# Kernel optimization log

Hardware: AMD Instinct MI355X
Metric: run time of the kernel (lower is better)

## Reference

```python
import jax, jax.numpy as jnp
from jax import lax

D_MODEL = 1024
BATCH = 4
SEQ = 8192
DEPTH = 2

N_EVEN = (DEPTH + 1) // 2
N_ODD = DEPTH // 2
D_FF = 2816
EPS = 1e-6
ROPE_THETA = 500000.0
HEAD_DIM = 64
ROT_DIM = HEAD_DIM // 4
Q_BLOCK = 128
NEG = -1e30
BIG = 1e30

LRU_WIDTH = D_MODEL // 2
LRU_BLOCKS = 8
LRU_BLOCK_DIM = LRU_WIDTH // LRU_BLOCKS
CONV_WIDTH = 4
LRU_C = 8.0
MOBA_HEADS = (D_MODEL // 2) // HEAD_DIM
MOBA_WIDTH = MOBA_HEADS * HEAD_DIM
MOBA_BLOCK = 256
MOBA_TOPK = 3
IN0_WIDTH = 2 * LRU_WIDTH + 3 * MOBA_WIDTH
MIX0_WIDTH = LRU_WIDTH + MOBA_WIDTH

NSA_HEADS = D_MODEL // HEAD_DIM
NSA_KV_GROUPS = 2
NSA_HPG = NSA_HEADS // NSA_KV_GROUPS
CMP_LEN = 32
CMP_STRIDE = 16
SEL_BLOCK = 64
SEL_TOPK = 16
WINDOW = 512
CMP_HIDDEN = 128
NSA_QD = NSA_HEADS * HEAD_DIM
NSA_KVD = NSA_KV_GROUPS * HEAD_DIM
IN1_WIDTH = NSA_QD + 6 * NSA_KVD + 3 * NSA_HEADS
MIX1_WIDTH = NSA_QD


def rmsnorm(x, g):
    xf = x.astype(jnp.float32)
    y = xf * lax.rsqrt(jnp.mean(xf * xf, axis=-1, keepdims=True) + EPS)
    return (y * g.astype(jnp.float32)).astype(x.dtype)


def modulate(h, shift, scale):
    return h * (1.0 + scale[:, None, :]) + shift[:, None, :]


def swiglu(h, w1, w2):
    a, b = jnp.split(h @ w1, 2, axis=-1)
    return (jax.nn.silu(a) * b) @ w2


def rope_partial(x, pos):
    half = ROT_DIM // 2
    freqs = ROPE_THETA ** (-jnp.arange(half, dtype=jnp.float32) * 2.0 / ROT_DIM)
    ang = pos[:, None] * freqs[None, :]
    cos = jnp.cos(ang).astype(x.dtype)
    sin = jnp.sin(ang).astype(x.dtype)
    x1 = x[..., :half]
    x2 = x[..., half:ROT_DIM]
    return jnp.concatenate([x1 * cos - x2 * sin, x2 * cos + x1 * sin, x[..., ROT_DIM:]], axis=-1)


def masked_softmax(logits, mask):
    p = jax.nn.softmax(jnp.where(mask, logits, NEG), axis=-1)
    return jnp.where(mask, p, 0.0)


def causal_depthwise_conv(x, w, b):
    y = lax.conv_general_dilated(x, w[:, None, :], window_strides=(1,),
                                 padding=((CONV_WIDTH - 1, 0),),
                                 dimension_numbers=('NWC', 'WIO', 'NWC'),
                                 feature_group_count=x.shape[-1])
    return y + b


def rg_lru(x, wa, ba, wx, bx, lam):
    B, S, C = x.shape
    xb = x.reshape(B, S, LRU_BLOCKS, LRU_BLOCK_DIM)
    r = jax.nn.sigmoid(jnp.einsum('bsni,nij->bsnj', xb, wa) + ba).reshape(B, S, C)
    i = jax.nn.sigmoid(jnp.einsum('bsni,nij->bsnj', xb, wx) + bx).reshape(B, S, C)
    log_a = -LRU_C * r.astype(jnp.float32) * jax.nn.softplus(-lam.astype(jnp.float32))
    a = jnp.exp(log_a)
    mult = jnp.sqrt(-jnp.expm1(2.0 * log_a))
    bterm = mult * (i * x).astype(jnp.float32)

    def combine(left, right):
        a_l, b_l = left
        a_r, b_r = right
        return a_l * a_r, a_r * b_l + b_r

    _, h = lax.associative_scan(combine, (a, bterm), axis=1)
    return h.astype(x.dtype)


def moba_attention(q, k, v):
    B, H, S, dh = q.shape
    scale = dh ** -0.5
    nb = -(-S // MOBA_BLOCK)
    pad = nb * MOBA_BLOCK - S
    kp = jnp.pad(k, ((0, 0), (0, 0), (0, pad), (0, 0))).reshape(B, H, nb, MOBA_BLOCK, dh)
    vp = jnp.pad(v, ((0, 0), (0, 0), (0, pad), (0, 0))).reshape(B, H, nb, MOBA_BLOCK, dh)
    centroid = jnp.mean(kp.astype(jnp.float32), axis=3)
    t = jnp.arange(S)
    qblk = t // MOBA_BLOCK
    gate = jnp.einsum('bhsd,bhnd->bhsn', q.astype(jnp.float32), centroid)
    past = jnp.arange(nb)[None, :] < qblk[:, None]
    gate = jnp.where(past, gate, -jnp.inf)
    _, top_idx = lax.top_k(gate, min(MOBA_TOPK, nb))
    own = jnp.broadcast_to(qblk[:, None], (B, H, S, 1)).astype(top_idx.dtype)
    sel_idx = jnp.concatenate([top_idx, own], axis=-1)
    sel_valid = jnp.concatenate([top_idx < qblk[:, None], jnp.ones((B, H, S, 1), bool)], axis=-1)

    nq = S // Q_BLOCK

    def to_blocks(a):
        return jnp.moveaxis(a.reshape(B, H, nq, Q_BLOCK, *a.shape[3:]), 2, 0)

    b_ix = jnp.arange(B)[:, None, None, None]
    h_ix = jnp.arange(H)[None, :, None, None]
    offs = jnp.arange(MOBA_BLOCK)

    def step(args):
        qb, idx, valid, t0 = args
        kg = kp[b_ix, h_ix, idx]
        vg = vp[b_ix, h_ix, idx]
        s = jnp.einsum('bhqd,bhqnkd->bhqnk', qb, kg).astype(jnp.float32) * scale
        tq = t0 + jnp.arange(Q_BLOCK)
        kpos = idx[..., None] * MOBA_BLOCK + offs
        mask = valid[..., None] & (kpos <= tq[:, None, None])
        p = masked_softmax(s.reshape(B, H, Q_BLOCK, -1), mask.reshape(B, H, Q_BLOCK, -1)).reshape(s.shape)
        return jnp.einsum('bhqnk,bhqnkd->bhqd', p.astype(v.dtype), vg)

    out = lax.map(step, (to_blocks(q), to_blocks(sel_idx), to_blocks(sel_valid), jnp.arange(nq) * Q_BLOCK))
    return jnp.moveaxis(out, 0, 2).reshape(B, H, S, dh)


def mixer_lru_moba(h, in_w, conv_w, conv_b, wa, ba, wx, bx, lam, out_w, pos):
    B, S, _ = h.shape
    u = h @ in_w
    o1 = LRU_WIDTH
    o2 = 2 * LRU_WIDTH
    x_lru, g_lru, q, k, v = jnp.split(u, [o1, o2, o2 + MOBA_WIDTH, o2 + 2 * MOBA_WIDTH], axis=-1)
    xc = causal_depthwise_conv(x_lru, conv_w, conv_b)
    y_lru = rg_lru(xc, wa, ba, wx, bx, lam) * jax.nn.gelu(g_lru)

    def heads(a):
        return a.reshape(B, S, MOBA_HEADS, HEAD_DIM).transpose(0, 2, 1, 3)

    q = rope_partial(heads(q), pos)
    k = rope_partial(heads(k), pos)
    y_att = moba_attention(q, k, heads(v)).transpose(0, 2, 1, 3).reshape(B, S, MOBA_WIDTH)
    return jnp.concatenate([y_lru, y_att], axis=-1) @ out_w


def compress(kv, pos_emb, w1, w2):
    B, G, S, dh = kv.shape
    c = kv.reshape(B, G, S // CMP_STRIDE, CMP_STRIDE, dh)
    blocks = jnp.concatenate([c[:, :, :-1], c[:, :, 1:]], axis=3)
    nc = blocks.shape[2]
    blocks = (blocks + pos_emb).reshape(B, G, nc, CMP_LEN * dh)
    return jax.nn.gelu(blocks @ w1) @ w2


def mixer_nsa(h, in_w, cmp_pos, cmp_w1, cmp_w2, out_w, pos):
    B, S, _ = h.shape
    G, R, dh = NSA_KV_GROUPS, NSA_HPG, HEAD_DIM
    scale = dh ** -0.5
    u = h @ in_w
    cuts = [NSA_QD + i * NSA_KVD for i in range(7)]
    q, kc, vc, ks, vs, kw, vw, gl = jnp.split(u, cuts, axis=-1)
    q = q.reshape(B, S, G, R, dh).transpose(0, 2, 3, 1, 4)

    def kvh(a):
        return a.reshape(B, S, G, dh).transpose(0, 2, 1, 3)

    q_rope = rope_partial(q, pos)
    kcmp = compress(kvh(kc), cmp_pos[0], cmp_w1[0], cmp_w2[0])
    vcmp = compress(kvh(vc), cmp_pos[1], cmp_w1[1], cmp_w2[1])
    nc = kcmp.shape[2]
    ns = S // SEL_BLOCK
    ks_blocks = rope_partial(kvh(ks), pos).reshape(B, G, ns, SEL_BLOCK, dh)
    vs_blocks = kvh(vs).reshape(B, G, ns, SEL_BLOCK, dh)
    kw_pad = jnp.pad(rope_partial(kvh(kw), pos), ((0, 0), (0, 0), (WINDOW, 0), (0, 0)))
    vw_pad = jnp.pad(kvh(vw), ((0, 0), (0, 0), (WINDOW, 0), (0, 0)))
    gates = jax.nn.sigmoid(gl).reshape(B, S, NSA_HEADS, 3)

    cmp_end = jnp.arange(nc) * CMP_STRIDE + CMP_LEN - 1
    ci = jnp.arange(nc)[:, None] * CMP_STRIDE
    sj = jnp.arange(ns)[None, :] * SEL_BLOCK
    overlap = jnp.clip(jnp.minimum(ci + CMP_LEN, sj + SEL_BLOCK) - jnp.maximum(ci, sj), 0, None).astype(jnp.float32) / CMP_LEN
    n_sel = min(SEL_TOPK, ns)
    b_ix = jnp.arange(B)[:, None, None, None]
    g_ix = jnp.arange(G)[None, :, None, None]
    offs = jnp.arange(SEL_BLOCK)
    jn = jnp.arange(ns)
    nq = S // Q_BLOCK

    def to_blocks(a):
        return jnp.moveaxis(a.reshape(B, G, R, nq, Q_BLOCK, dh), 3, 0)

    def step(args):
        qn, qr, t0 = args
        tq = t0 + jnp.arange(Q_BLOCK)
        s_c = jnp.einsum('bgrqd,bgcd->bgrqc', qn, kcmp).astype(jnp.float32) * scale
        p_c = masked_softmax(s_c, cmp_end[None, :] <= tq[:, None])
        o_c = jnp.einsum('bgrqc,bgcd->bgrqd', p_c.astype(vcmp.dtype), vcmp)
        imp = jnp.einsum('bgrqc,cn->bgqn', p_c, overlap)
        blk_t = tq // SEL_BLOCK
        forced = (jn[None, :] == 0) | (jn[None, :] == blk_t[:, None]) | (jn[None, :] == blk_t[:, None] - 1)
        imp = jnp.where(forced, BIG, imp)
        imp = jnp.where(jn[None, :] <= blk_t[:, None], imp, -jnp.inf)
        _, idx = lax.top_k(imp, n_sel)
        kg = ks_blocks[b_ix, g_ix, idx]
        vg = vs_blocks[b_ix, g_ix, idx]
        s_s = jnp.einsum('bgrqd,bgqnkd->bgrqnk', qr, kg).astype(jnp.float32) * scale
        kpos = idx[..., None] * SEL_BLOCK + offs
        m_s = (kpos <= tq[:, None, None])[:, :, None]
        p_s = masked_softmax(s_s.reshape(B, G, R, Q_BLOCK, -1), m_s.reshape(B, G, 1, Q_BLOCK, -1)).reshape(s_s.shape)
        o_s = jnp.einsum('bgrqnk,bgqnkd->bgrqd', p_s.astype(vg.dtype), vg)
        kwb = lax.dynamic_slice_in_dim(kw_pad, t0, Q_BLOCK + WINDOW, axis=2)
        vwb = lax.dynamic_slice_in_dim(vw_pad, t0, Q_BLOCK + WINDOW, axis=2)
        s_w = jnp.einsum('bgrqd,bgkd->bgrqk', qr, kwb).astype(jnp.float32) * scale
        kpos_w = t0 - WINDOW + jnp.arange(Q_BLOCK + WINDOW)
        diff = tq[:, None] - kpos_w[None, :]
        m_w = (diff >= 0) & (diff < WINDOW) & (kpos_w[None, :] >= 0)
        p_w = masked_softmax(s_w, m_w)
        o_w = jnp.einsum('bgrqk,bgkd->bgrqd', p_w.astype(vwb.dtype), vwb)
        return jnp.stack([o_c, o_s, o_w], axis=-2)

    out = lax.map(step, (to_blocks(q), to_blocks(q_rope), jnp.arange(nq) * Q_BLOCK))
    out = out.transpose(1, 0, 4, 2, 3, 5, 6).reshape(B, S, NSA_HEADS, 3, dh)
    y = jnp.einsum('bshc,bshcd->bshd', gates, out).reshape(B, S, MIX1_WIDTH)
    return y @ out_w


def setup_inputs(seed: int = 0) -> dict:
    key = jax.random.key(seed)
    ks = jax.random.split(key, 24)
    f32 = jnp.float32
    D = D_MODEL

# ... rest of the reference not shown
```

## Files before the change

### kernel.hip

```cpp
#include <hip/hip_runtime.h>
#include <hip/hip_cooperative_groups.h>
#include <stdint.h>
#include <stdio.h>
#include <string.h>
namespace cg = cooperative_groups;

typedef unsigned short u16;
typedef __attribute__((ext_vector_type(8))) short bf16x8;
typedef __attribute__((ext_vector_type(4))) short s16x4;
typedef __attribute__((ext_vector_type(4))) float f32x4;
typedef __attribute__((ext_vector_type(16))) float f32x16;
typedef __attribute__((ext_vector_type(4))) int i32x4;
typedef __attribute__((ext_vector_type(4))) unsigned u32x4;
typedef __attribute__((ext_vector_type(2))) unsigned u32x2;

#define DI __device__ __forceinline__
#define MFMA32(a, b, c) __builtin_amdgcn_mfma_f32_32x32x16_bf16((a), (b), (c), 0, 0, 0)
#define MFMA16(a, b, c) __builtin_amdgcn_mfma_f32_16x16x32_bf16((a), (b), (c), 0, 0, 0)

constexpr int NB = 4, SEQ = 8192, DM = 1024, NT = NB * SEQ, DFF = 2816;
constexpr int IN0 = 2560, IN1 = 1840, IN1P = 2048;
constexpr int NTHR = 512;
constexpr int NJOBS = 32;

struct TJob { const float* src; u16* dst; int K, N, ldn, perm, tile0, ntn; };

struct Params {
  const float *x, *c, *mod_w, *mod_b, *norm_g, *ffn_w1, *ffn_w2, *mix0_in_w, *conv_w, *conv_b, *wa, *ba, *wx, *bx, *lam,
      *mix0_out_w, *mix1_in_w, *cmp_pos, *cmp_w1, *cmp_w2, *mix1_out_w, *fng;
  float* out;
  u16 *wt1, *wt2, *wtin0, *wtout0, *wtin1, *wtout1, *wtcmp, *wat;
  float *mod, *rope, *cvec, *cent, *lrusum, *pq;
  u16 *h, *big, *vt, *kcmp, *vcmpT;
  unsigned *mcnt, *mlist, *ctr, *xcnt, *lbar;
  u16* part;
  TJob jobs[NJOBS];
  int njobs, ntr_tiles;
};

typedef const __attribute__((address_space(4))) Params* PP;
DI PP launder_p(PP p) { asm volatile("" : "+s"(p)); return p; }

typedef __attribute__((ext_vector_type(2))) float f32x2_;
typedef __attribute__((ext_vector_type(2))) __bf16 bf16x2_;
DI uint32_t pack2(float a, float b) {
  f32x2_ v = {a, b};
  return __builtin_bit_cast(uint32_t, __builtin_convertvector(v, bf16x2_));
}
DI u16 f2bf(float f) { return (u16)(pack2(f, 0.f) & 0xffffu); }
DI float bf2f(u16 h) { return __uint_as_float(((uint32_t)h) << 16); }
DI float bflo(uint32_t w) { return __uint_as_float(w << 16); }
DI float bfhi(uint32_t w) { return __uint_as_float(w & 0xffff0000u); }

DI void wt16(u16* p, u16 v) { *p = v; }
DI void wt32u(unsigned* p, unsigned v) { *p = v; }
DI void wt32f(float* p, float v) { *p = v; }
DI void wt64(void* p, u32x2 v) { *(u32x2*)p = v; }
DI void wt128(void* p, u32x4 v) { *(u32x4*)p = v; }
DI bf16x8 pack8(float a0, float a1, float a2, float a3, float a4, float a5, float a6, float a7) {
  u32x4 p;
  asm volatile("v_cvt_pk_bf16_f32 %0, %4, %5\n\tv_cvt_pk_bf16_f32 %1, %6, %7\n\tv_cvt_pk_bf16_f32 %2, %8, %9\n\tv_cvt_pk_bf16_f32 %3, %10, %11\n\ts_nop 1"
               : "=&v"(p[0]), "=&v"(p[1]), "=&v"(p[2]), "=&v"(p[3])
               : "v"(a0), "v"(a1), "v"(a2), "v"(a3), "v"(a4), "v"(a5), "v"(a6), "v"(a7));
  return __builtin_bit_cast(bf16x8, p);
}
DI int launder(int v) { asm volatile("" : "+v"(v)); return v; }
DI int lane_id_() { int l = __builtin_amdgcn_mbcnt_hi(-1, __builtin_amdgcn_mbcnt_lo(-1, 0)); asm volatile("" : "+v"(l)); return l; }
DI int grab_begin(int ws, unsigned* ctr) {
  int v = 0;
  if (ws == 0 && lane_id_() == 0) v = (int)atomicAdd(ctr, 1u);
  return v;
}
DI int grab_end(int ws, int v, char* shm) {
  int* slot = (int*)(shm + 150016);
  __syncthreads();
  if (ws == 0 && lane_id_() == 0) *slot = v;
  __syncthreads();
  return *slot;
}
DI int grab(int ws, unsigned* ctr, char* shm) { return grab_end(ws, grab_begin(ws, ctr), shm); }
DI int mytid(int ws) { return launder(ws * 64 + lane_id_()); }
template <int M> DI int shxi(int v) {
  if (M < 32) return __builtin_amdgcn_ds_swizzle(v, (M << 10) | 0x1f);
  auto r = __builtin_amdgcn_permlane32_swap((unsigned)v, (unsigned)v, false, false);
  return (int)(r[0] ^ r[1] ^ (unsigned)v);
}
DI float sum8(float v) {
  v += __int_as_float(__builtin_amdgcn_update_dpp(0, __float_as_int(v), 0xB1, 0xF, 0xF, true));
  v += __int_as_float(__builtin_amdgcn_update_dpp(0, __float_as_int(v), 0x4E, 0xF, 0xF, true));
  v += __int_as_float(__builtin_amdgcn_update_dpp(0, __float_as_int(v), 0x141, 0xF, 0xF, true));
  return v;
}
DI float xmax32(float v) {
  auto r = __builtin_amdgcn_permlane32_swap(__float_as_uint(v), __float_as_uint(v), false, false);
  return fmaxf(__uint_as_float(r[0]), __uint_as_float(r[1]));
}
DI float xsum32(float v) {
  auto r = __builtin_amdgcn_permlane32_swap(__float_as_uint(v), __float_as_uint(v), false, false);
  return __uint_as_float(r[0]) + __uint_as_float(r[1]);
}
template <int M> DI float shxf(float v) { return __int_as_float(shxi<M>(__float_as_int(v))); }
DI float sigmoidf_(float x) { return __builtin_amdgcn_rcpf(1.f + __expf(-x)); }
DI float gelu_tanh(float x) {
  const float z = 0.7978845608028654f * (x + 0.044715f * x * x * x);
  const float th = 1.f - 2.f * __builtin_amdgcn_rcpf(1.f + __expf(2.f * z));
  return 0.5f * x * (1.f + th);
}

template <int KS> DI int lds_byte(int r, int c) {
  int st = (r >> 4) * KS + (c >> 5), ob = (r & 15) * 64 + (c & 31) * 2;
  return st * 1024 + (ob ^ (((ob >> 9) & 1) << 5));
}
template <int KS> DI void stage_rc(int b, int& R, int& C) {
  int st = b >> 10, sb = b & 1023, swz = sb ^ (((sb >> 9) & 1) << 5);
  R = (st / KS) * 16 + swz / 64;
  C = (st % KS) * 32 + (swz % 64) / 2;
}
#define WAIT_V(n) asm volatile("s_waitcnt vmcnt(%0)" ::"n"(n) : "memory")

struct TileDesc { const u16* a; long lda, kts; const u16* b; long ldb; int nt; };

typedef f32x4 Acc8[2][2][4][2];
template <class Epi>
DI void gemm_tile(int ws, char* shmc, const TileDesc& td, Epi& epi, int pm, int pn, bool first, bool has_next, const TileDesc& tdn) {
  constexpr int BK = 64, HALF = 128, HT = HALF * BK;
  u16* shm = (u16*)shmc;
  const int tid = mytid(ws), wid = tid >> 6, lane = tid & 63, wr = wid >> 2, wc = wid & 3, fr = lane & 15, fq = lane >> 4;
  const u16* ABASE = td.a;
  const u16* BBASE = td.b;
  const long lda = td.lda, kts = td.kts, ldb = td.ldb;
  const int nt = td.nt;
#define SA(b, h) (shm + ((b) * 2 + (h)) * HT)
#define SB(b, h) (shm + (4 + (b) * 2 + (h)) * HT)
  unsigned voffA, voffB;
  {
    int r0_, c0_;
    stage_rc<2>(tid * 16, r0_, c0_);
    voffA = (unsigned)(r0_ * (int)lda + c0_);
    voffB = (unsigned)(r0_ * (int)ldb + c0_);
  }
#define STAGE_A(P, hf, kt)                                                                                     \
  do {                                                                                                         \
    _Pragma("unroll") for (int _i = 0; _i < 2; ++_i)                                                           \
      __builtin_amdgcn_global_load_lds((const unsigned*)((ABASE + (long)((hf) * HALF + 64 * _i) * lda + (long)(kt) * kts) + voffA), \
                                       (__attribute__((address_space(3))) unsigned*)((char*)(P) + tid * 16 + _i * 8192), 16, 0, 0); \
  } while (0)
#define STAGE_B(P, hf, kt)                                                                                     \
  do {                                                                                                         \
    _Pragma("unroll") for (int _i = 0; _i < 2; ++_i)                                                           \
      __builtin_amdgcn_global_load_lds((const unsigned*)((BBASE + (long)((hf) * HALF + 64 * _i) * ldb + (long)(kt) * BK) + voffB), \
                                       (__attribute__((address_space(3))) unsigned*)((char*)(P) + tid * 16 + _i * 8192), 16, 0, 0); \
  } while (0)
#define LDA_(dst, b, h)                                    \
  _Pragma("unroll") for (int m = 0; m < 4; ++m)            \
  _Pragma("unroll") for (int k = 0; k < 2; ++k)            \
      dst[m][k] = *(const bf16x8*)((const char*)SA(b, h) + lds_byte<2>(wr * 64 + m * 16 + fr, k * 32 + fq * 8))
#define LDB_(dst, b, h)                                    \
  _Pragma("unroll") for (int n = 0; n < 2; ++n)            \
  _Pragma("unroll") for (int k = 0; k < 2; ++k)            \
      dst[n][k] = *(const bf16x8*)((const char*)SB(b, h) + lds_byte<2>(wc * 32 + n * 16 + fr, k * 32 + fq * 8))
#define MMA_(ai, bj, AT, BT)                                                           \
  do {                                                                                 \
    __builtin_amdgcn_s_setprio(1);                                                     \
    _Pragma("unroll") for (int m = 0; m < 4; ++m)                                      \
    _Pragma("unroll") for (int n = 0; n < 2; ++n)                                      \
    _Pragma("unroll") for (int k = 0; k < 2; ++k)                                      \
        acc[ai][bj][m][n] = MFMA16(AT[m][k], BT[n][k], acc[ai][bj][m][n]);             \
    __builtin_amdgcn_s_setprio(0);                                                     \
  } while (0)
#define WV(n) asm volatile("s_waitcnt vmcnt(" #n ")" ::: "memory")
#define WL(n) asm volatile("s_waitcnt lgkmcnt(" #n ")" ::: "memory")
#define BAR __builtin_amdgcn_s_barrier()
#define SCHED __builtin_amdgcn_sched_barrier(0)
  Acc8 acc;
#pragma unroll
  for (int a = 0; a < 2; ++a)
#pragma unroll
    for (int b = 0; b < 2; ++b)
#pragma unroll
      for (int m = 0; m < 4; ++m)
#pragma unroll
        for (int n = 0; n < 2; ++n) acc[a][b][m][n] = f32x4{0.f, 0.f, 0.f, 0.f};
  bf16x8 At[4][2], B0[2][2], B1[2][2];
  if (first) {
    STAGE_B(SB(0, 0), 0, 0); STAGE_A(SA(0, 0), 0, 0);
    STAGE_B(SB(0, 1), 1, 0); STAGE_A(SA(0, 1), 1, 0);
  }
  if (wr == 1) BAR;
  WV(4); BAR;
  STAGE_B(SB(1, 0), 0, 1); STAGE_A(SA(1, 0), 0, 1); STAGE_B(SB(1, 1), 1, 1);
  WV(6); BAR;
  for (int t = 0; t < nt - 2; t += 2) {
    LDB_(B0, 0, 0); SCHED; LDA_(At, 0, 0); STAGE_A(SA(1, 1), 1, t + 1);
    WL(8); BAR; WL(0); MMA_(0, 0, At, B0); BAR; SCHED;
    LDB_(B1, 0, 1); STAGE_B(SB(0, 0), 0, t + 2);
    BAR; WL(0); MMA_(0, 1, At, B1); BAR;
    LDA_(At, 0, 1); STAGE_A(SA(0, 0), 0, t + 2);
    BAR; WL(0); MMA_(1, 0, At, B0); BAR; SCHED;
    STAGE_B(SB(0, 1), 1, t + 2);
    WV(6); BAR; MMA_(1, 1, At, B1); BAR;
    LDB_(B0, 1, 0); SCHED; LDA_(At, 1, 0); STAGE_A(SA(0, 1), 1, t + 2);
    WL(8); BAR; WL(0); MMA_(0, 0, At, B0); BAR; SCHED;
    LDB_(B1, 1, 1); STAGE_B(SB(1, 0), 0, t + 3);
    BAR; WL(0); MMA_(0, 1, At, B1); BAR;
    LDA_(At, 1, 1); STAGE_A(SA(1, 0), 0, t + 3);
    BAR; WL(0); MMA_(1, 0, At, B0); BAR; SCHED;
    STAGE_B(SB(1, 1), 1, t + 3);
    WV(6); BAR; MMA_(1, 1, At, B1); BAR;
  }
  { LDB_(B0, 0, 0); LDA_(At, 0, 0); STAGE_A(SA(1, 1), 1, nt - 1);
    BAR; WL(0); MMA_(0, 0, At, B0); BAR;
    LDB_(B1, 0, 1); BAR; WL(0); MMA_(0, 1, At, B1); BAR;
    LDA_(At, 0, 1); WV(4); BAR; WL(0); MMA_(1, 0, At, B0); MMA_(1, 1, At, B1); BAR; }
  { LDB_(B0, 1, 0); LDA_(At, 1, 0); WV(2); BAR; WL(0); MMA_(0, 0, At, B0); BAR;
    LDB_(B1, 1, 1); WV(0); BAR; WL(0); MMA_(0, 1, At, B1); BAR;
    LDA_(At, 1, 1); BAR; WL(0); MMA_(1, 0, At, B0); MMA_(1, 1, At, B1); BAR; }
  if (wr == 0) BAR;
  if (has_next) {
    ABASE = tdn.a;
    BBASE = tdn.b;
    STAGE_B(SB(0, 0), 0, 0); STAGE_A(SA(0, 0), 0, 0);
    STAGE_B(SB(0, 1), 1, 0); STAGE_A(SA(0, 1), 1, 0);
  }
  epi(pm, pn, acc, wr, wc, fr, fq);
  asm volatile("s_waitcnt vmcnt(0)" ::: "memory");
  __syncthreads();
#undef SA
#undef SB
#undef STAGE_A
#undef STAGE_B
#undef LDA_
#undef LDB_
#undef MMA_
#undef WV
#undef WL
#undef BAR
#undef SCHED
}

template <class Desc, class Epi>
DI void gemm_phase(int ws, int gx, int gslot, char* shm, int nM, int nN, Desc desc, Epi epi) {
  const int ntiles = nM * nN;
  const int G = gridDim.x, bid = blockIdx.x;
  const bool xcdmap = (G % 8 == 0) && (ntiles % 8 == 0);
// ... 638 lines not shown
    int base = 0;
    for (int w = 0; w < wid; ++w) base += wtot[w];
    const int excl = base + sc - (c0 + c1);
    if (tid == 0) pre[0] = 0;
    pre[2 * tid + 1] = excl + c0;
    pre[2 * tid + 2] = excl + c0 + c1;
  }
  __syncthreads();
  const int total = pre[1024];
  const int row = tid >> 3, seg = tid & 7;
  u32x4 kr[4], vr[4];
  auto locate = [&](int it, int& li, int& chunk) {
    int lo = 0, hi = 1024;
    while (hi - lo > 1) {
      const int mid = (lo + hi) >> 1;
      if (pre[mid] <= it) lo = mid; else hi = mid;
    }
    li = lo;
    chunk = it - pre[lo];
  };
  auto issue = [&](int li) {
    const int bh = li >> 5, n = li & 31, b = bh >> 3, h = bh & 7;
    const u16* kbase = u + ((long)b * SEQ + n * 256) * IN0 + 1536 + h * 64;
    const u16* vbase = p->vt + ((long)bh * 64) * SEQ + n * 256;
#pragma unroll
    for (int st = 0; st < 4; ++st) {
      kr[st] = *(const u32x4*)(kbase + (long)(st * 64 + row) * IN0 + seg * 8);
      vr[st] = *(const u32x4*)(vbase + (long)row * SEQ + st * 64 + seg * 8);
    }
  };
  int li = 0, chunk = 0;
  int* gslot = (int*)(shm + 150016);
  int it = grab(ws, p->ctr + 2, shm);
  if (it < total) { locate(it, li, chunk); issue(li); }
#pragma unroll 1
  while (it < total) {
    const int bh = li >> 5, n = li & 31, b = bh >> 3, h = bh & 7;
    const int cnt = (int)p->mcnt[li];
    __syncthreads();
#pragma unroll
    for (int st = 0; st < 4; ++st) {
      *(u32x4*)(kvb + st * 2 * KVT + row * KVS + seg * 8) = kr[st];
      *(u32x4*)(kvb + st * 2 * KVT + KVT + row * KVS + seg * 8) = vr[st];
    }
    const int e = chunk * 256 + wid * 32 + rl;
    const bool valid = e < cnt;
    const unsigned ent = p->mlist[(long)bh * 126976 + moba_off(n) + (valid ? e : 0)];
    const int tq = (int)(ent >> 2), slot = (int)(ent & 3u);
    bf16x8 qf[4];
    load_qf(qf, u + ((long)b * SEQ + tq) * IN0 + 1024 + h * 64, hh);
    qf[0] = rope_frag(qf[0], p->rope + tq * 16, hh);
    if (tid == 0) *gslot = (int)atomicAdd(p->ctr + 2, 1u);
    f32x16 o[2];
#pragma unroll
    for (int db = 0; db < 2; ++db)
#pragma unroll
      for (int i = 0; i < 16; ++i) o[db][i] = 0.f;
    float m = -1e30f, l = 0.f;
    __syncthreads();
    const int itn = *gslot;
    int lin = 0, chunkn = 0;
    if (itn < total) { locate(itn, lin, chunkn); issue(lin); }
#pragma unroll
    for (int st = 0; st < 4; ++st) {
      f32x16 s[2];
      qk_tile(kvb + st * 2 * KVT, qf, s, rl, hh);
      osm<0>(s, 0xffffffffu, m, l, o);
      pv_tile(kvb + st * 2 * KVT + KVT, s, o, rl, hh);
    }
    if (valid) {
      u16* pe = p->part + (((long)bh * SEQ + tq) * 3 + slot) * 72;
      store_o(pe + 8, o, 1.f / l, hh);
      if (hh == 0) { wt32f((float*)pe, m); wt32f((float*)pe + 1, l); }
    }
    li = lin; chunk = chunkn; it = itn;
  }
  __syncthreads();
}

DI void moba_own_item(int ws, PP p, char* shm, int item) {
  const int tid = mytid(ws), wid = tid >> 6, lane = tid & 63, rl = lane & 31, hh = lane >> 5;
  const int qb = 31 - (item >> 5), b = (item >> 3) & 3, h = item & 7;
  const int t0 = qb * 256;
  const u16* u = p->big;
  u16* kvb = (u16*)shm;
  const int tq = t0 + wid * 32 + rl;
  bf16x8 qf[4];
  load_qf(qf, u + ((long)b * SEQ + tq) * IN0 + 1024 + h * 64, hh);
  qf[0] = rope_frag(qf[0], p->rope + tq * 16, hh);
  f32x16 o[2];
#pragma unroll
  for (int db = 0; db < 2; ++db)
#pragma unroll
    for (int i = 0; i < 16; ++i) o[db][i] = 0.f;
  float m = -1e30f, l = 0.f;
  const u16* kbase = u + ((long)b * SEQ + t0) * IN0 + 1536 + h * 64;
  const u16* vbase = p->vt + ((long)(b * 8 + h) * 64) * SEQ + t0;
  auto tf = [&](int i, const u16*& kp, long& ldk, const u16*& vp, long& ldv) {
    kp = kbase + (long)i * 64 * IN0; ldk = IN0;
    vp = vbase + i * 64; ldv = SEQ;
  };
  auto body = [&](int i, const u16* Ks, const u16* Vs) {
    const uint32_t vm = range_mask(i * 64, 0, wid * 32 + rl, hh);
    if (__ballot(vm != 0) != 0ull) {
      f32x16 s[2];
      qk_tile(Ks, qf, s, rl, hh);
      online_softmax(s, vm, m, l, o);
      pv_tile(Vs, s, o, rl, hh);
    }
  };
  kv_loop(kvb, 4, tid, tf, body);
  const int nsl = qb < 3 ? qb : 3;
#pragma unroll 1
  for (int sl = 0; sl < nsl; ++sl) {
    const u16* pe = p->part + (((long)(b * 8 + h) * SEQ + tq) * 3 + sl) * 72;
    const float ms = ((const float*)pe)[0], ls = ((const float*)pe)[1];
    const float mn = fmaxf(m, ms);
    const float a = fexp2(m - mn), c = fexp2(ms - mn) * ls;
#pragma unroll
    for (int db = 0; db < 2; ++db)
#pragma unroll
      for (int q = 0; q < 4; ++q) {
        const u32x2 w = *(const u32x2*)(pe + 8 + db * 32 + 8 * q + 4 * hh);
        o[db][4 * q] = o[db][4 * q] * a + c * bflo(w[0]);
        o[db][4 * q + 1] = o[db][4 * q + 1] * a + c * bfhi(w[0]);
        o[db][4 * q + 2] = o[db][4 * q + 2] * a + c * bflo(w[1]);
        o[db][4 * q + 3] = o[db][4 * q + 3] * a + c * bfhi(w[1]);
      }
    l = l * a + c;
    m = mn;
  }
  store_o(p->h + ((long)b * SEQ + tq) * DM + 512 + h * 64, o, 1.f / l, hh);
}

DI void rope1_phase(int ws, PP p) {
  const int tid = mytid(ws);
  u16* u = p->big;
  for (int e = blockIdx.x * NTHR + tid; e < NT * 4; e += gridDim.x * NTHR) {
    const int trow = e >> 2, w = e & 3, pos = trow & (SEQ - 1);
    u16* ptr = u + (long)trow * IN1P + ((w & 2) ? 1536 : 1280) + (w & 1) * 64;
    u32x4 a = *(const u32x4*)ptr, bq = *(const u32x4*)(ptr + 8);
    const float* cs = p->rope + pos * 16;
    float x1[8], x2[8], r1[8], r2[8];
#pragma unroll
    for (int q = 0; q < 4; ++q) { x1[2 * q] = bflo(a[q]); x1[2 * q + 1] = bfhi(a[q]); x2[2 * q] = bflo(bq[q]); x2[2 * q + 1] = bfhi(bq[q]); }
#pragma unroll
    for (int i = 0; i < 8; ++i) { r1[i] = x1[i] * cs[i] - x2[i] * cs[8 + i]; r2[i] = x2[i] * cs[i] + x1[i] * cs[8 + i]; }
    u32x4 oa = {pack2(r1[0], r1[1]), pack2(r1[2], r1[3]), pack2(r1[4], r1[5]), pack2(r1[6], r1[7])};
    u32x4 ob = {pack2(r2[0], r2[1]), pack2(r2[2], r2[3]), pack2(r2[4], r2[5]), pack2(r2[6], r2[7])};
    wt128(ptr, oa);
    wt128(ptr + 8, ob);
  }
}
DI void cmpfin_phase(int ws, PP p, char* shm) {
  const int tid = mytid(ws);
  float* hid = (float*)shm;
  float* w2s = (float*)(shm + 4096);
  int kvl = -1;
  for (int it = blockIdx.x; it < 1024; it += gridDim.x) {
    const int kv = it >> 9, bg = (it >> 6) & 7, i0 = (it & 63) * 8;
    const int row = tid >> 6, n = tid & 63, i = i0 + row;
    const float* pq = p->pq + ((long)kv * 4096 + bg * 512) * 256;
    __syncthreads();
    if (kv != kvl) {
      const float* w2 = p->cmp_w2 + (long)kv * 128 * 64;
      for (int e = tid; e < 128 * 64; e += NTHR) w2s[e] = w2[e];
      kvl = kv;
    }
#pragma unroll
    for (int hf = 0; hf < 2; ++hf) {
      const int nn = n + hf * 64;
      float v = 0.f;
      if (i < 511) v = gelu_tanh(pq[(long)i * 256 + nn] + pq[(long)(i + 1) * 256 + 128 + nn] + p->cvec[kv * 128 + nn]);
      hid[row * 128 + nn] = v;
    }
    __syncthreads();
    float acc = 0.f;
#pragma unroll 8
    for (int k = 0; k < 128; ++k) acc += hid[row * 128 + k] * w2s[k * 64 + n];
    if (i < 511) {
      if (kv == 0) wt16(p->kcmp + ((long)bg * 512 + i) * 64 + n, f2bf(acc));
      else wt16(p->vcmpT + ((long)bg * 64 + n) * 512 + i, f2bf(acc));
    }
  }
  __syncthreads();
}

DI void nsa_item(int ws, PP p, char* shm, int item) {
  const int tid = mytid(ws), wid = tid >> 6, lane = tid & 63, rl = lane & 31, hh = lane >> 5;
  const int tt = 255 - (item >> 3), bg = item & 7, b = bg >> 1, g = bg & 1;
  const int t0 = tt * 32, tokl = wid * 4 + (rl >> 3), tok = t0 + tokl, r = rl & 7, hq = g * 8 + r;
  const u16* u = p->big;
  u16* kvb = (u16*)shm;
  float* impm = (float*)(shm + 36864);
  float* imps = (float*)(shm + 53760);
  float* vals = (float*)(shm + 70656);
  unsigned char* selb = (unsigned char*)(shm + 147456);
  uint32_t* un = (uint32_t*)(shm + 147968);
  int* tl = (int*)(shm + 148032);
  __syncthreads();
  for (int i = tid; i < 2 * 32 * 132; i += NTHR) impm[i] = 0.f;
  if (tid < 8) un[tid] = 0;
  const u16* qrow = u + ((long)b * SEQ + tok) * IN1P + hq * 64;
  bf16x8 qn[4], qr[4];
  load_qf(qn, qrow, hh);
  qr[0] = rope_frag(qn[0], p->rope + tok * 16, hh);
  qr[1] = qn[1]; qr[2] = qn[2]; qr[3] = qn[3];
  float gt[3];
#pragma unroll
  for (int br = 0; br < 3; ++br) gt[br] = sigmoidf_(bf2f(qrow[1792 - hq * 64 + hq * 3 + br]));
  f32x16 yacc[2], o[2];
#pragma unroll
  for (int db = 0; db < 2; ++db)
#pragma unroll
    for (int i = 0; i < 16; ++i) { yacc[db][i] = 0.f; o[db][i] = 0.f; }
  {
    const int nct = (t0 >> 10) + 1;
    const int cmax = (tok - 31) >> 4;
    const u16* kc = p->kcmp + (long)bg * 512 * 64;
    const u16* vc = p->vcmpT + (long)bg * 64 * 512;
    auto tf = [&](int i, const u16*& kp, long& ldk, const u16*& vp, long& ldv) {
      kp = kc + (long)i * 64 * 64; ldk = 64;
      vp = vc + i * 64; ldv = 512;
    };
    float m = -1e30f, l = 0.f;
    auto body1 = [&](int i, const u16* Ks, const u16* Vs) {
      const uint32_t vm = range_mask(i * 64, 0, cmax, hh);
      f32x16 s[2];
      qk_tile(Ks, qn, s, rl, hh);
      float mx = -1e30f;
#pragma unroll
      for (int kb = 0; kb < 2; ++kb)
#pragma unroll
        for (int ii = 0; ii < 16; ++ii) {
          float v = s[kb][ii] * SCL2;
          v = ((vm >> (kb * 16 + ii)) & 1u) ? v : -1e30f;
          s[kb][ii] = v;
          mx = fmaxf(mx, v);
        }
      mx = xmax32(mx);
      const float mn = fmaxf(m, mx);
      float rs = 0.f;
#pragma unroll
      for (int kb = 0; kb < 2; ++kb)
#pragma unroll
        for (int ii = 0; ii < 16; ++ii) rs += ((vm >> (kb * 16 + ii)) & 1u) ? fexp2(s[kb][ii] - mn) : 0.f;
      rs = xsum32(rs);
      l = l * fexp2(m - mn) + rs;
      m = mn;
    };
    kv_loop(kvb, nct, tid, tf, body1);
    const float invl = l > 0.f ? 1.f / l : 0.f;
    auto body2 = [&](int i, const u16* Ks, const u16* Vs) {
      const uint32_t vm = range_mask(i * 64, 0, cmax, hh);
      f32x16 s[2];
      qk_tile(Ks, qn, s, rl, hh);
#pragma unroll
      for (int kb = 0; kb < 2; ++kb)
#pragma unroll
        for (int ii = 0; ii < 16; ++ii) s[kb][ii] = ((vm >> (kb * 16 + ii)) & 1u) ? fexp2(__builtin_fmaf(s[kb][ii], SCL2, -m)) * invl : 0.f;
      pv_tile(Vs, s, o, rl, hh);
#pragma unroll
      for (int kb = 0; kb < 2; ++kb)
#pragma unroll
        for (int q4 = 0; q4 < 4; ++q4) {
          float mainv = s[kb][4 * q4] + s[kb][4 * q4 + 1] + s[kb][4 * q4 + 2] + 0.5f * s[kb][4 * q4 + 3];
          float sp = 0.5f * s[kb][4 * q4 + 3];
          mainv = sum8(mainv);
          sp = sum8(sp);
          if (r == 0) {
            const int j = 16 * i + 8 * kb + 2 * q4 + hh;
            impm[tokl * 132 + j] = mainv;
            imps[tokl * 132 + j + 1] = sp;
          }
        }
    };
    kv_loop(kvb, nct, tid, tf, body2);
#pragma unroll
    for (int db = 0; db < 2; ++db)
#pragma unroll
      for (int i = 0; i < 16; ++i) { yacc[db][i] = gt[0] * o[db][i]; o[db][i] = 0.f; }
  }
  __syncthreads();
  {
    const int tk = tid >> 4, jg = tid & 15, blk = (t0 + tk) >> 6;
    float v[8];
#pragma unroll
    for (int e = 0; e < 8; ++e) {
      const int j = jg * 8 + e;
      float x = impm[tk * 132 + j] + imps[tk * 132 + j];
      if (j == 0 || j == blk || j == blk - 1) x = 1e30f;
      if (j > blk) x = -INFINITY;
      v[e] = x;
      vals[tk * 132 + j] = x;
    }
    uint32_t key[8];
#pragma unroll
    for (int e = 0; e < 8; ++e) {
      const uint32_t uu = __float_as_uint(v[e]);
      key[e] = (uu & 0x80000000u) ? ~uu : (uu | 0x80000000u);
    }
    auto rowsum = [](int c) {
      c += __builtin_amdgcn_update_dpp(0, c, 0x128, 0xF, 0xF, true);
      c += __builtin_amdgcn_update_dpp(0, c, 0x124, 0xF, 0xF, true);
      c += __builtin_amdgcn_update_dpp(0, c, 0x122, 0xF, 0xF, true);
      c += __builtin_amdgcn_update_dpp(0, c, 0x121, 0xF, 0xF, true);
      return c;
    };
    uint32_t pfx = 0;
#pragma unroll 1
    for (int b = 31; b >= 0; --b) {
      const uint32_t cand = pfx | (1u << b);
      int c = 0;
// ... 63 lines not shown
      const int ng = (ntl + 3) >> 2;
      const int row = tid >> 3, seg = tid & 7;
      u32x4 kr[4], vr[4];
      auto issue = [&](int g4) {
#pragma unroll
        for (int t = 0; t < 4; ++t) {
          const int idx = g4 * 4 + t;
          if (idx < ntl) {
            const int j = tl[idx];
            kr[t] = *(const u32x4*)(kb_ + ((long)j * 64 + row) * IN1P + seg * 8);
            vr[t] = *(const u32x4*)(vb_ + (long)row * SEQ + j * 64 + seg * 8);
          }
        }
      };
      auto wr = [&](int g4, int buf) {
#pragma unroll
        for (int t = 0; t < 4; ++t) {
          if (g4 * 4 + t < ntl) {
            u16* kd = kvb + (buf * 4 + t) * 2 * KVT;
            *(u32x4*)(kd + row * KVS + seg * 8) = kr[t];
            *(u32x4*)(kd + KVT + row * KVS + seg * 8) = vr[t];
          }
        }
      };
      __syncthreads();
      issue(0);
      wr(0, 0);
      __syncthreads();
#pragma unroll 1
      for (int g4 = 0; g4 < ng; ++g4) {
        if (g4 + 1 < ng) issue(g4 + 1);
#pragma unroll 1
        for (int t = 0; t < 4; ++t) {
          const int idx = g4 * 4 + t;
          if (idx < ntl) {
            const u16* kd = kvb + ((g4 & 1) * 4 + t) * 2 * KVT;
            body(idx, kd, kd + KVT);
          }
        }
        if (g4 + 1 < ng) wr(g4 + 1, (g4 + 1) & 1);
        __syncthreads();
      }
    }
    const float sc = gt[1] / l;
#pragma unroll
    for (int db = 0; db < 2; ++db)
#pragma unroll
      for (int i = 0; i < 16; ++i) { yacc[db][i] += sc * o[db][i]; o[db][i] = 0.f; }
  }
  {
    const int jlo = (t0 > 511 ? t0 - 511 : 0) >> 6, jhi = (t0 + 31) >> 6;
    const u16* kb_ = u + (long)b * SEQ * IN1P + 1536 + g * 64;
    const u16* vb_ = p->vt + (long)(8 + bg) * 64 * SEQ;
    auto tf = [&](int i, const u16*& kp, long& ldk, const u16*& vp, long& ldv) {
      const int j = jlo + i;
      kp = kb_ + (long)j * 64 * IN1P; ldk = IN1P;
      vp = vb_ + j * 64; ldv = SEQ;
    };
    float m = -1e30f, l = 0.f;
    auto body = [&](int i, const u16* Ks, const u16* Vs) {
      const int j = jlo + i;
      const uint32_t vm = range_mask(j * 64, tok - 511, tok, hh);
      if (__ballot(vm != 0) != 0ull) {
        f32x16 s[2];
        qk_tile(Ks, qr, s, rl, hh);
        online_softmax(s, vm, m, l, o);
        pv_tile(Vs, s, o, rl, hh);
      }
    };
    kv_loop(kvb, jhi - jlo + 1, tid, tf, body);
    const float sc = gt[2] / l;
#pragma unroll
    for (int db = 0; db < 2; ++db)
#pragma unroll
      for (int i = 0; i < 16; ++i) yacc[db][i] += sc * o[db][i];
  }
  store_o(p->h + ((long)b * SEQ + tok) * DM + hq * 64, yacc, 1.f, hh);
}

DI void local_barrier(unsigned* ctr, unsigned target, int ws) {
  asm volatile("s_waitcnt vmcnt(0)" ::: "memory");
  __syncthreads();
  if (ws == 0 && lane_id_() == 0) {
    __hip_atomic_fetch_add(ctr, 1u, __ATOMIC_RELAXED, __HIP_MEMORY_SCOPE_AGENT);
    unsigned sp = 0;
    while (__hip_atomic_load(ctr, __ATOMIC_RELAXED, __HIP_MEMORY_SCOPE_AGENT) < target) {
      __builtin_amdgcn_s_sleep(1);
      if (++sp > (1u << 22)) break;
    }
    __builtin_amdgcn_fence(__ATOMIC_ACQUIRE, "agent");
    asm volatile("s_waitcnt vmcnt(0)" ::: "memory");
  }
  __syncthreads();
}

__global__ void __launch_bounds__(NTHR) fwd_kernel(Params pk) {
  __shared__ __attribute__((aligned(1024))) char shm[151552];
  cg::grid_group grid = cg::this_grid();
  const PP p0 = (PP)__builtin_amdgcn_kernarg_segment_ptr();
  const int ws = __builtin_amdgcn_readfirstlane(threadIdx.x >> 6);
  prep_phase(ws, launder_p(p0), shm);
  grid.sync();
  int gx = blockIdx.x & 7, gslot = blockIdx.x >> 3;
  bool loc = false;
  unsigned lep = 0;
  {
    int* cs_ = (int*)(shm + 150024);
    if (ws == 0 && lane_id_() == 0) {
      const unsigned xcc = (unsigned)__builtin_amdgcn_s_getreg((3 << 11) | 20) & 0xFu;
      cs_[0] = (int)xcc;
      cs_[1] = (int)__hip_atomic_fetch_add(p0->xcnt + xcc, 1u, __ATOMIC_RELAXED, __HIP_MEMORY_SCOPE_AGENT);
      unsigned sp = 0, sum = 0;
      bool ok = false;
      for (;;) {
        sum = 0;
        ok = true;
        for (int j = 0; j < 16; ++j) {
          const unsigned c = __hip_atomic_load(p0->xcnt + j, __ATOMIC_RELAXED, __HIP_MEMORY_SCOPE_AGENT);
          sum += c;
          if (j < 8 ? (c != 32u) : (c != 0u)) ok = false;
        }
        if (sum == gridDim.x || ++sp > (1u << 20)) break;
        __builtin_amdgcn_s_sleep(1);
      }
      cs_[2] = (ok && sum == gridDim.x && gridDim.x == 256) ? 1 : 0;
    }
    __syncthreads();
    if (cs_[2]) { gx = cs_[0]; gslot = cs_[1]; loc = true; }
    __syncthreads();
  }
  auto seam = [&]() {
    if (loc) { ++lep; local_barrier(p0->lbar + gx * 64, lep * (gridDim.x >> 3), ws); }
    else grid.sync();
  };
  auto half = [&](const int l, const int s) __attribute__((always_inline)) {
    {
      PP p = launder_p(p0);
      const float* modl = p->mod + (long)l * 4 * 9216;
      const float* xin = (l == 0 && s == 0) ? p->x : p->out;
      norm_phase(ws, gx, gslot, xin, p->h, p->norm_g + (l * 3 + (s == 0 ? 0 : 2)) * DM, modl + (s == 0 ? 0 : 6) * DM, modl + (s == 0 ? 1 : 7) * DM);
      seam();
      p = launder_p(p0);
      {
        const u16* W = p->wt1 + (long)(l * 2 + s) * 5632 * 1024;
        u16* act = p->big;
        auto desc = [&](int pm, int pn) { return TileDesc{p->h + (long)pm * 256 * DM, DM, 64, W + (long)pn * 256 * DM, DM, DM / 64}; };
        auto epi = [&](int pm, int pn, Acc8& acc, int wr, int wc, int fr, int fq) {
#pragma unroll
          for (int ai = 0; ai < 2; ++ai)
#pragma unroll
            for (int bj = 0; bj < 2; ++bj)
#pragma unroll
              for (int m = 0; m < 4; ++m)
#pragma unroll
                for (int j = 0; j < 4; ++j) {
                  float a = acc[ai][bj][m][0][j], b = acc[ai][bj][m][1][j];
                  float v = a * __builtin_amdgcn_rcpf(1.f + __expf(-a)) * b;
                  long row = (long)pm * 256 + ai * 128 + wr * 64 + m * 16 + fq * 4 + j;
                  int col = pn * 128 + (bj * 4 + wc) * 16 + fr;
                  wt16(act + row * DFF + col, f2bf(v));
                }
        };
        gemm_phase(ws, gx, gslot, shm, NT / 256, 5632 / 256, desc, epi);
      }
      seam();
      p = launder_p(p0);
      modl = p->mod + (long)l * 4 * 9216;
      xin = (l == 0 && s == 0) ? p->x : p->out;
      {
        const u16* W = p->wt2 + (long)(l * 2 + s) * 1024 * DFF;
        const float* gate = modl + (s == 0 ? 2 : 8) * DM;
        float* xo = p->out;
        auto desc = [&](int pm, int pn) { return TileDesc{p->big + (long)pm * 256 * DFF, DFF, 64, W + (long)pn * 256 * DFF, DFF, DFF / 64}; };
        auto epi = [&](int pm, int pn, Acc8& acc, int wr, int wc, int fr, int fq) {
          const int b = (pm * 256) >> 13;
#pragma unroll
          for (int bj = 0; bj < 2; ++bj)
#pragma unroll
            for (int n = 0; n < 2; ++n) {
              const int col = pn * 256 + bj * 128 + wc * 32 + n * 16 + fr;
              const float gv = 0.5f * gate[(long)b * 9216 + col];
#pragma unroll
              for (int ai = 0; ai < 2; ++ai)
#pragma unroll
                for (int m = 0; m < 4; ++m) {
#pragma unroll
                  for (int j = 0; j < 4; ++j) {
                    long row = (long)pm * 256 + ai * 128 + wr * 64 + m * 16 + fq * 4 + j;
                    wt32f(xo + row * DM + col, xin[row * DM + col] + gv * acc[ai][bj][m][n][j]);
                  }
                  asm volatile("" ::: "memory");
                }
            }
        };
        gemm_phase(ws, gx, gslot, shm, NT / 256, DM / 256, desc, epi);
      }
      seam();
      if (s == 0) {
        p = launder_p(p0);
        modl = p->mod + (long)l * 4 * 9216;
        norm_phase(ws, gx, gslot, p->out, p->h, p->norm_g + (l * 3 + 1) * DM, modl + 3 * DM, modl + 4 * DM);
        seam();
        if (l == 0) {
          p = launder_p(p0);
          {
            u16* uu = p->big;
            u16* vt = p->vt;
            auto desc = [&](int pm, int pn) { return TileDesc{p->h + (long)pm * 256 * DM, DM, 64, p->wtin0 + (long)pn * 256 * DM, DM, DM / 64}; };
            auto epi = [&](int pm, int pn, Acc8& acc, int wr, int wc, int fr, int fq) {
#pragma unroll
              for (int ai = 0; ai < 2; ++ai)
#pragma unroll
                for (int bj = 0; bj < 2; ++bj)
#pragma unroll
                  for (int m = 0; m < 4; ++m)
#pragma unroll
                    for (int n = 0; n < 2; ++n) {
                      const int col = pn * 256 + bj * 128 + wc * 32 + n * 16 + fr;
                      const long row0 = (long)pm * 256 + ai * 128 + wr * 64 + m * 16 + fq * 4;
                      const f32x4 v = acc[ai][bj][m][n];
                      if (col >= 2048) {
                        const int vc = col - 2048, bb = (int)(row0 >> 13), t = (int)(row0 & 8191);
                        u32x2 pk = {pack2(v[0], v[1]), pack2(v[2], v[3])};
                        wt64(vt + ((long)(bb * 8 + (vc >> 6)) * 64 + (vc & 63)) * SEQ + t, pk);
                      } else {
#pragma unroll
                        for (int j = 0; j < 4; ++j) wt16(uu + (row0 + j) * IN0 + col, f2bf(v[j]));
                      }
                    }
            };
            gemm_phase(ws, gx, gslot, shm, NT / 256, IN0 / 256, desc, epi);
          }
          grid.sync();
          p = launder_p(p0);
          kprep0_phase(ws, p, shm);
          p = launder_p(p0);
#pragma unroll 1
          for (int it = grab(ws, p->ctr + 0, shm); it < 512;) {
            const int nx_ = grab_begin(ws, p->ctr + 0);
            lru_item<false>(ws, p, shm, it);
            it = grab_end(ws, nx_, shm);
          }
          grid.sync();
          p = launder_p(p0);
#pragma unroll 1
          for (int it = grab(ws, p->ctr + 1, shm); it < 1024;) {
            const int nx_ = grab_begin(ws, p->ctr + 1);
            moba_gate_item(ws, p, shm, it);
            it = grab_end(ws, nx_, shm);
          }
          grid.sync();
          p = launder_p(p0);
          moba_gather_phase(ws, p, shm);
          p = launder_p(p0);
#pragma unroll 1
          for (int it = grab(ws, p->ctr + 3, shm); it < 512;) {
            const int nx_ = grab_begin(ws, p->ctr + 3);
            lru_item<true>(ws, p, shm, it);
            it = grab_end(ws, nx_, shm);
          }
          grid.sync();
          p = launder_p(p0);
#pragma unroll 1
          for (int it = grab(ws, p->ctr + 4, shm); it < 1024;) {
            const int nx_ = grab_begin(ws, p->ctr + 4);
            moba_own_item(ws, p, shm, it);
            it = grab_end(ws, nx_, shm);
          }
          grid.sync();
        }
        if (l == 1) {
          p = launder_p(p0);
          {
            u16* uu = p->big;
            u16* vt = p->vt;
            auto desc = [&](int pm, int pn) { return TileDesc{p->h + (long)pm * 256 * DM, DM, 64, p->wtin1 + (long)pn * 256 * DM, DM, DM / 64}; };
            auto epi = [&](int pm, int pn, Acc8& acc, int wr, int wc, int fr, int fq) {
#pragma unroll
              for (int ai = 0; ai < 2; ++ai)
#pragma unroll
                for (int bj = 0; bj < 2; ++bj) {
                  const int c64 = (pn * 256 + bj * 128 + wc * 32) >> 6;
                  const bool isv = (c64 == 22 || c64 == 23 || c64 == 26 || c64 == 27);
#pragma unroll
                  for (int m = 0; m < 4; ++m)
#pragma unroll
                    for (int n = 0; n < 2; ++n) {
                      const int col = pn * 256 + bj * 128 + wc * 32 + n * 16 + fr;
                      const long row0 = (long)pm * 256 + ai * 128 + wr * 64 + m * 16 + fq * 4;
                      const f32x4 v = acc[ai][bj][m][n];
                      if (isv) {
                        const int bb = (int)(row0 >> 13), t = (int)(row0 & 8191);
                        const int which = c64 >= 26 ? 1 : 0, gg = c64 & 1;
                        u32x2 pk = {pack2(v[0], v[1]), pack2(v[2], v[3])};
                        wt64(vt + ((long)(which * 8 + bb * 2 + gg) * 64 + (col & 63)) * SEQ + t, pk);
                      } else if (col < IN1) {
#pragma unroll
                        for (int j = 0; j < 4; ++j) wt16(uu + (row0 + j) * IN1P + col, f2bf(v[j]));
                      }
                    }
                }
            };
            gemm_phase(ws, gx, gslot, shm, NT / 256, IN1P / 256, desc, epi);
          }
          grid.sync();
          p = launder_p(p0);
          rope1_phase(ws, p);
          p = launder_p(p0);
          {
            float* pq = p->pq;
            auto desc = [&](int pm, int pn) {
              const int kv = pm >> 4, rr = pm & 15, bg = rr >> 1, j0 = (rr & 1) * 256;
              return TileDesc{p->big + ((long)(bg >> 1) * SEQ + 16 * j0) * IN1P + 1024 + kv * 128 + (bg & 1) * 64, 16 * IN1P, IN1P,
                              p->wtcmp + (long)kv * 256 * 1024, 1024, 16};
            };
            auto epi = [&](int pm, int pn, Acc8& acc, int wr, int wc, int fr, int fq) {
#pragma unroll
              for (int ai = 0; ai < 2; ++ai)
#pragma unroll
                for (int bj = 0; bj < 2; ++bj)
#pragma unroll
                  for (int m = 0; m < 4; ++m)
#pragma unroll
                    for (int n = 0; n < 2; ++n)
#pragma unroll
                      for (int j = 0; j < 4; ++j)
                        wt32f(pq + ((long)pm * 256 + ai * 128 + wr * 64 + m * 16 + fq * 4 + j) * 256 + bj * 128 + wc * 32 + n * 16 + fr, acc[ai][bj][m][n][j]);
            };
            gemm_phase(ws, gx, gslot, shm, 32, 1, desc, epi);
          }
          grid.sync();
          p = launder_p(p0);
          cmpfin_phase(ws, p, shm);
          grid.sync();
          p = launder_p(p0);
#pragma unroll 1
          for (int it = grab(ws, p->ctr + 5, shm); it < 2048;) {
            const int nx_ = grab_begin(ws, p->ctr + 5);
            nsa_item(ws, p, shm, it);
            it = grab_end(ws, nx_, shm);
          }
          grid.sync();
        }
        {
          p = launder_p(p0);
          modl = p->mod + (long)l * 4 * 9216;
          const u16* W = l == 0 ? p->wtout0 : p->wtout1;
          const float* gate = modl + 5 * DM;
          float* xo = p->out;
          auto desc = [&](int pm, int pn) { return TileDesc{p->h + (long)pm * 256 * DM, DM, 64, W + (long)pn * 256 * DM, DM, DM / 64}; };
          auto epi = [&](int pm, int pn, Acc8& acc, int wr, int wc, int fr, int fq) {
            const int b = (pm * 256) >> 13;
#pragma unroll
            for (int bj = 0; bj < 2; ++bj)
#pragma unroll
              for (int n = 0; n < 2; ++n) {
                const int col = pn * 256 + bj * 128 + wc * 32 + n * 16 + fr;
                const float gv = gate[(long)b * 9216 + col];
#pragma unroll
                for (int ai = 0; ai < 2; ++ai)
#pragma unroll
                  for (int m = 0; m < 4; ++m) {
#pragma unroll
                    for (int j = 0; j < 4; ++j) {
                      long row = (long)pm * 256 + ai * 128 + wr * 64 + m * 16 + fq * 4 + j;
                      wt32f(xo + row * DM + col, xo[row * DM + col] + gv * acc[ai][bj][m][n][j]);
                    }
                    asm volatile("" ::: "memory");
                  }
              }
          };
          gemm_phase(ws, gx, gslot, shm, NT / 256, DM / 256, desc, epi);
          seam();
        }
      }
    }
  };
  half(0, 0);
  half(0, 1);
  half(1, 0);
  half(1, 1);
  { PP p = launder_p(p0); final_norm_phase(ws, gx, gslot, p->out, p->fng); }
}

extern "C" void kernel_launch(void* const* d_in, const int* in_sizes, int n_in, void* d_out, int out_size, void* d_ws, size_t ws_size,
                              hipStream_t stream) {
  Params p;
  memset(&p, 0, sizeof(p));
  const float** fp = (const float**)&p.x;
  for (int i = 0; i < 22; ++i) fp[i] = (const float*)d_in[i];
  p.out = (float*)d_out;
  char* ws = (char*)d_ws;
  size_t off = 0;
  auto take = [&](size_t bytes) { char* r = ws + off; off += (bytes + 255) & ~(size_t)255; return r; };
  p.wt1 = (u16*)take((size_t)4 * 5632 * 1024 * 2);
  p.wt2 = (u16*)take((size_t)4 * 1024 * DFF * 2);
  p.wtin0 = (u16*)take((size_t)IN0 * 1024 * 2);
  p.wtout0 = (u16*)take((size_t)1024 * 1024 * 2);
  p.wtin1 = (u16*)take((size_t)IN1P * 1024 * 2);
  p.wtout1 = (u16*)take((size_t)1024 * 1024 * 2);
  p.wtcmp = (u16*)take((size_t)2 * 256 * 1024 * 2);
  p.wat = (u16*)take((size_t)2 * 8 * 64 * 64 * 2);
  p.mod = (float*)take((size_t)2 * 4 * 9216 * 4);
  p.rope = (float*)take((size_t)SEQ * 16 * 4);
  p.cvec = (float*)take(2 * 128 * 4);
  p.cent = (float*)take((size_t)4 * 8 * 32 * 64 * 4);
  p.lrusum = (float*)take((size_t)4 * 128 * 512 * 2 * 4);
  p.pq = (float*)take((size_t)2 * 4096 * 256 * 4);
  p.h = (u16*)take((size_t)NT * 1024 * 2);
  p.big = (u16*)take((size_t)NT * DFF * 2);
  p.vt = (u16*)take((size_t)NT * 512 * 2);
  p.kcmp = (u16*)take((size_t)8 * 512 * 64 * 2);
  p.vcmpT = (u16*)take((size_t)8 * 512 * 64 * 2);
  p.mcnt = (unsigned*)take(1024 * 4);
  p.ctr = (unsigned*)take(64 * 4);
  p.xcnt = (unsigned*)take(64 * 4);
  p.lbar = (unsigned*)take(8 * 64 * 4);
  p.mlist = (unsigned*)take((size_t)32 * 126976 * 4);
  p.part = (u16*)take((size_t)NT * 8 * 3 * 144);
  int nj = 0, t0 = 0;
  auto add = [&](const float* src, u16* dst, int K, int N, int ldn, int perm, int npad) {
    TJob& j = p.jobs[nj++];
    j.src = src; j.dst = dst; j.K = K; j.N = N; j.ldn = ldn; j.perm = perm; j.tile0 = t0; j.ntn = npad / 64;
    t0 += (K / 64) * ((npad / 64 + 3) / 4);
  };
  for (int i = 0; i < 4; ++i) add(p.ffn_w1 + (size_t)i * 1024 * 5632, p.wt1 + (size_t)i * 5632 * 1024, 1024, 5632, 5632, 1, 5632);
  for (int i = 0; i < 4; ++i) add(p.ffn_w2 + (size_t)i * DFF * 1024, p.wt2 + (size_t)i * 1024 * DFF, DFF, 1024, 1024, 0, 1024);
  add(p.mix0_in_w, p.wtin0, 1024, IN0, IN0, 0, IN0);
  add(p.mix0_out_w, p.wtout0, 1024, 1024, 1024, 0, 1024);
  add(p.mix1_in_w, p.wtin1, 1024, IN1, IN1, 0, IN1P);
  add(p.mix1_out_w, p.wtout1, 1024, 1024, 1024, 0, 1024);
  for (int kv = 0; kv < 2; ++kv)
    for (int hf = 0; hf < 2; ++hf)
      add(p.cmp_w1 + ((size_t)kv * 2048 + hf * 1024) * 128, p.wtcmp + ((size_t)kv * 256 + hf * 128) * 1024, 1024, 128, 128, 0, 128);
  for (int n = 0; n < 8; ++n) add(p.wa + (size_t)n * 4096, p.wat + (size_t)n * 4096, 64, 64, 64, 0, 64);
  for (int n = 0; n < 8; ++n) add(p.wx + (size_t)n * 4096, p.wat + (size_t)(8 + n) * 4096, 64, 64, 64, 0, 64);
  p.njobs = nj;
  p.ntr_tiles = t0;

  static int grid_blocks = 0;
  if (!grid_blocks) {
    int dev = 0, cus = 0, per_cu = 0;
    (void)hipGetDevice(&dev);
    (void)hipDeviceGetAttribute(&cus, hipDeviceAttributeMultiprocessorCount, dev);
    (void)hipOccupancyMaxActiveBlocksPerMultiprocessor(&per_cu, fwd_kernel, NTHR, 0);
    if (per_cu < 1) per_cu = 1;
    grid_blocks = cus * 1;
  }
  void* args[] = {&p};
  hipError_t e = hipLaunchCooperativeKernel((void*)fwd_kernel, dim3(grid_blocks), dim3(NTHR), args, 0, stream);
  if (e != hipSuccess) fprintf(stderr, "cooperative launch failed: %s (grid %d)\n", hipGetErrorString(e), grid_blocks);
}
```

Baseline: 5.076 ms.

## Pack bf16 epilogue stores into 32-bit pairs via DPP and relax cmpfin grid sync

GEMM epilogues for the SwiGLU up-projection and the layer-0 input projection now exchange values between neighbouring lanes with a DPP swap, so each lane writes two 32-bit words holding two adjacent bf16 columns instead of four scattered 16-bit stores. This halves the number of store instructions and makes the writes wider. Separately, the compression-finish phase is repartitioned so each group of workgroups only consumes the kv/bg slices produced by its own group. That lets a lighter seam() replace the grid-wide barrier between the compression GEMM and cmpfin, but correctness now depends on that group-to-data mapping holding.

```diff
diff --git a/kernel.hip b/kernel.hip
--- a/kernel.hip
+++ b/kernel.hip
@@ -90,6 +90,16 @@
   v += __int_as_float(__builtin_amdgcn_update_dpp(0, __float_as_int(v), 0x4E, 0xF, 0xF, true));
   v += __int_as_float(__builtin_amdgcn_update_dpp(0, __float_as_int(v), 0x141, 0xF, 0xF, true));
   return v;
+}
+DI float dppx1(float v) { return __int_as_float(__builtin_amdgcn_update_dpp(0, __float_as_int(v), 0xB1, 0xF, 0xF, true)); }
+DI void store_pair_bf16(u16* base_even, long ld, bool odd, float v0, float v1, float v2, float v3) {
+  const float sx = odd ? v0 : v2, sy = odd ? v1 : v3;
+  const float rx = dppx1(sx), ry = dppx1(sy);
+  const uint32_t p0 = odd ? pack2(rx, v2) : pack2(v0, rx);
+  const uint32_t p1 = odd ? pack2(ry, v3) : pack2(v1, ry);
+  u16* q = base_even + (odd ? 2 * ld : 0);
+  *(uint32_t*)q = p0;
+  *(uint32_t*)(q + ld) = p1;
 }
 DI float xmax32(float v) {
   auto r = __builtin_amdgcn_permlane32_swap(__float_as_uint(v), __float_as_uint(v), false, false);
@@ -1034,13 +1044,14 @@
     wt128(ptr + 8, ob);
   }
 }
-DI void cmpfin_phase(int ws, PP p, char* shm) {
+DI void cmpfin_phase(int ws, int gx, int gslot, PP p, char* shm) {
   const int tid = mytid(ws);
   float* hid = (float*)shm;
   float* w2s = (float*)(shm + 4096);
   int kvl = -1;
-  for (int it = blockIdx.x; it < 1024; it += gridDim.x) {
-    const int kv = it >> 9, bg = (it >> 6) & 7, i0 = (it & 63) * 8;
+  const int slots = gridDim.x >> 3;
+  for (int li = gslot; li < 128; li += slots) {
+    const int kv = gx >> 2, bg = 2 * (gx & 3) + (li >> 6), i0 = (li & 63) * 8;
     const int row = tid >> 6, n = tid & 63, i = i0 + row;
     const float* pq = p->pq + ((long)kv * 4096 + bg * 512) * 256;
     __syncthreads();
@@ -1410,13 +1421,16 @@
             for (int bj = 0; bj < 2; ++bj)
 #pragma unroll
               for (int m = 0; m < 4; ++m)
-#pragma unroll
-                for (int j = 0; j < 4; ++j) {
-                  float a = acc[ai][bj][m][0][j], b = acc[ai][bj][m][1][j];
-                  float v = a * __builtin_amdgcn_rcpf(1.f + __expf(-a)) * b;
-                  long row = (long)pm * 256 + ai * 128 + wr * 64 + m * 16 + fq * 4 + j;
-                  int col = pn * 128 + (bj * 4 + wc) * 16 + fr;
-                  wt16(act + row * DFF + col, f2bf(v));
+                {
+                  float v[4];
+#pragma unroll
+                  for (int j = 0; j < 4; ++j) {
+                    float a = acc[ai][bj][m][0][j], b = acc[ai][bj][m][1][j];
+                    v[j] = a * __builtin_amdgcn_rcpf(1.f + __expf(-a)) * b;
+                  }
+                  const long row0 = (long)pm * 256 + ai * 128 + wr * 64 + m * 16 + fq * 4;
+                  const int cole = pn * 128 + (bj * 4 + wc) * 16 + (fr & ~1);
+                  store_pair_bf16(act + row0 * DFF + cole, DFF, fr & 1, v[0], v[1], v[2], v[3]);
                 }
         };
         gemm_phase(ws, gx, gslot, shm, NT / 256, 5632 / 256, desc, epi);
@@ -1482,8 +1496,7 @@
                         u32x2 pk = {pack2(v[0], v[1]), pack2(v[2], v[3])};
                         wt64(vt + ((long)(bb * 8 + (vc >> 6)) * 64 + (vc & 63)) * SEQ + t, pk);
                       } else {
-#pragma unroll
-                        for (int j = 0; j < 4; ++j) wt16(uu + (row0 + j) * IN0 + col, f2bf(v[j]));
+                        store_pair_bf16(uu + row0 * IN0 + (col & ~1), IN0, col & 1, v[0], v[1], v[2], v[3]);
                       }
                     }
             };
@@ -1587,9 +1600,9 @@
             };
             gemm_phase(ws, gx, gslot, shm, 32, 1, desc, epi);
           }
-          grid.sync();
+          seam();
           p = launder_p(p0);
-          cmpfin_phase(ws, p, shm);
+          cmpfin_phase(ws, gx, gslot, p, shm);
           grid.sync();
           p = launder_p(p0);
 #pragma unroll 1
```

Measured after the change: 5.027 ms. Within noise of the previous version (-1.0%).
